# Kernel tuning notes

Measured on AMD Instinct MI355X. Metric: run time of the kernel, lower is better.

## Reference

```python
import math
import jax, jax.numpy as jnp
from jax import lax
import numpy as np

D_MODEL = 1024
BATCH = 8
SEQ = 2048
DEPTH = 1

PLE_DIM = 256
Q_BLOCK = 128

NSA_HEADS = 8
NSA_GROUPS = 2
NSA_HPG = NSA_HEADS // NSA_GROUPS
HEAD_DIM = 64
CMP_BLOCK = 32
CMP_STRIDE = 16
CMP_HIDDEN = 256
SEL_BLOCK = 64
SEL_TOPK = 8
WINDOW = 512
SEL_FORCE = 1.0e4

DIFF_HEADS = 4
DIFF_DH = 64
DIFF_VDIM = 2 * DIFF_DH

PEER_HEADS = 8
PEER_NKEYS = 128
PEER_NEXPERTS = PEER_NKEYS * PEER_NKEYS
PEER_DKEY = 256
PEER_TOPK = 16
PEER_CHUNK = 128

NSA_WIDTH = NSA_HEADS * HEAD_DIM
NSA_KV = NSA_GROUPS * HEAD_DIM
DIFF_QK = DIFF_HEADS * DIFF_DH
DIFF_WIDTH = DIFF_HEADS * DIFF_VDIM
IN_SPLITS = (NSA_WIDTH, 6 * NSA_KV, 3 * NSA_HEADS, 2 * DIFF_QK, 2 * DIFF_QK, DIFF_WIDTH, D_MODEL, D_MODEL)
IN_COLS = NSA_WIDTH + 6 * NSA_KV + 3 * NSA_HEADS + 4 * DIFF_QK + DIFF_WIDTH + 2 * D_MODEL

DEEPNORM_ALPHA = (2.0 * DEPTH) ** 0.25
DEEPNORM_BETA = (8.0 * DEPTH) ** -0.25
NEG = -1.0e30


def alibi_slopes(n):
    return jnp.exp2(-8.0 * jnp.arange(1, n + 1, dtype=jnp.float32) / n)


def layer_norm(x, g, b, eps=1e-5):
    xf = x.astype(jnp.float32)
    mu = jnp.mean(xf, axis=-1, keepdims=True)
    var = jnp.mean(jnp.square(xf - mu), axis=-1, keepdims=True)
    return ((xf - mu) * lax.rsqrt(var + eps) * g.astype(jnp.float32) + b.astype(jnp.float32)).astype(x.dtype)


def masked_softmax(s, mask):
    s = jnp.where(mask, s, NEG)
    m = jnp.max(s, axis=-1, keepdims=True)
    e = jnp.where(mask, jnp.exp(s - m), 0.0)
    return e / jnp.maximum(jnp.sum(e, axis=-1, keepdims=True), 1e-30)


def compress_kv(kv, pos_emb, w1, w2):
    S = kv.shape[2]
    nc = (S - CMP_BLOCK) // CMP_STRIDE + 1
    idx = jnp.arange(nc)[:, None] * CMP_STRIDE + jnp.arange(CMP_BLOCK)[None, :]
    blocks = kv[:, :, idx] + pos_emb
    flat = blocks.reshape(blocks.shape[:3] + (CMP_BLOCK * HEAD_DIM,))
    return jax.nn.gelu(flat @ w1, approximate=False) @ w2


def cmp_to_sel_weights(nc, n_sel):
    c0 = jnp.arange(nc)[:, None] * CMP_STRIDE
    s0 = jnp.arange(n_sel)[None, :] * SEL_BLOCK
    ov = jnp.minimum(c0 + CMP_BLOCK, s0 + SEL_BLOCK) - jnp.maximum(c0, s0)
    return jnp.clip(ov, 0, None).astype(jnp.float32) / CMP_BLOCK


def token_mixers(h, w_in, cmp_pos_k, cmp_pos_v, cmp_k_w1, cmp_k_w2, cmp_v_w1, cmp_v_w2,
                 lam_q1, lam_k1, lam_q2, lam_k2, diff_norm_g, w_branch_nsa, w_branch_diff, w_out, layer_idx):
    B, S, _ = h.shape
    dt = h.dtype
    f32 = jnp.float32
    nq = S // Q_BLOCK
    proj = h @ w_in
    cuts = np.cumsum(IN_SPLITS)[:-1].tolist()
    q_n, kv_n, g_n, q_d, k_d, v_d, gate_a, gate_b = jnp.split(proj, cuts, axis=-1)

    q_n = q_n.reshape(B, S, NSA_GROUPS, NSA_HPG, HEAD_DIM).transpose(0, 2, 3, 1, 4) * (HEAD_DIM ** -0.5)
    kv_n = kv_n.reshape(B, S, 6, NSA_GROUPS, HEAD_DIM).transpose(2, 0, 3, 1, 4)
    k_c, v_c, k_s, v_s, k_w, v_w = [kv_n[j] for j in range(6)]
    kc = compress_kv(k_c, cmp_pos_k, cmp_k_w1, cmp_k_w2)
    vc = compress_kv(v_c, cmp_pos_v, cmp_v_w1, cmp_v_w2)
    nc = kc.shape[2]
    c_end = jnp.arange(nc) * CMP_STRIDE + (CMP_BLOCK - 1)
    n_sel = S // SEL_BLOCK
    k_sel = min(SEL_TOPK, n_sel)
    sel_w = cmp_to_sel_weights(nc, n_sel)
    ks_blk = k_s.reshape(B, NSA_GROUPS, n_sel, SEL_BLOCK, HEAD_DIM)
    vs_blk = v_s.reshape(B, NSA_GROUPS, n_sel, SEL_BLOCK, HEAD_DIM)
    kw_pad = jnp.pad(k_w, ((0, 0), (0, 0), (WINDOW, 0), (0, 0)))
    vw_pad = jnp.pad(v_w, ((0, 0), (0, 0), (WINDOW, 0), (0, 0)))
    gates_n = jax.nn.sigmoid(g_n.reshape(B, nq, Q_BLOCK, NSA_GROUPS, NSA_HPG, 3)).transpose(1, 0, 3, 4, 2, 5)
    slopes_n = alibi_slopes(NSA_HEADS).reshape(NSA_GROUPS, NSA_HPG)[None, :, :, None, None]
    q_n_blk = jnp.moveaxis(q_n.reshape(B, NSA_GROUPS, NSA_HPG, nq, Q_BLOCK, HEAD_DIM), 3, 0)
    bi = jnp.arange(B)[:, None, None, None]
    gi = jnp.arange(NSA_GROUPS)[None, :, None, None]

    q_d = q_d.reshape(B, S, 2, DIFF_HEADS, DIFF_DH) * (DIFF_DH ** -0.5)
    k_d = k_d.reshape(B, S, 2, DIFF_HEADS, DIFF_DH)
    q1_blk = jnp.moveaxis(q_d[:, :, 0].transpose(0, 2, 1, 3).reshape(B, DIFF_HEADS, nq, Q_BLOCK, DIFF_DH), 2, 0)
    q2_blk = jnp.moveaxis(q_d[:, :, 1].transpose(0, 2, 1, 3).reshape(B, DIFF_HEADS, nq, Q_BLOCK, DIFF_DH), 2, 0)
    k1 = k_d[:, :, 0].transpose(0, 2, 1, 3)
    k2 = k_d[:, :, 1].transpose(0, 2, 1, 3)
    v_d = v_d.reshape(B, S, DIFF_HEADS, DIFF_VDIM).transpose(0, 2, 1, 3)
    lam_init = 0.8 - 0.6 * math.exp(-0.3 * layer_idx)
    lam = (jnp.exp(jnp.sum(lam_q1.astype(f32) * lam_k1.astype(f32)))
           - jnp.exp(jnp.sum(lam_q2.astype(f32) * lam_k2.astype(f32))) + lam_init)
    slopes_d = alibi_slopes(DIFF_HEADS)[None, :, None, None]
    key_pos = jnp.arange(S)
    norm_g = diff_norm_g.astype(f32)

    def block(args):
        i, qn, gn, qa, qb = args
        t = i * Q_BLOCK + jnp.arange(Q_BLOCK)
        dist_c = (t[:, None] - c_end[None, :]).astype(f32)
        s = jnp.einsum('bghqd,bgcd->bghqc', qn, kc).astype(f32) - slopes_n * dist_c
        p_cmp = masked_softmax(s, dist_c >= 0)
        o_cmp = jnp.einsum('bghqc,bgcd->bghqd', p_cmp.astype(dt), vc)
        imp = jnp.einsum('bghqc,cj->bgqj', p_cmp, sel_w)
        jb = jnp.arange(n_sel)[None, :]
        cur = (t // SEL_BLOCK)[:, None]
        allowed = jb * SEL_BLOCK <= t[:, None]
        forced = (jb == 0) | (jb == cur) | (jb == cur - 1)
        score = jnp.where(forced, SEL_FORCE, jnp.where(allowed, imp, -SEL_FORCE))
        _, sel = lax.top_k(score, k_sel)
        L = k_sel * SEL_BLOCK
        ks = ks_blk[bi, gi, sel].reshape(B, NSA_GROUPS, Q_BLOCK, L, HEAD_DIM)
        vs = vs_blk[bi, gi, sel].reshape(B, NSA_GROUPS, Q_BLOCK, L, HEAD_DIM)
        pos = (sel[..., None] * SEL_BLOCK + jnp.arange(SEL_BLOCK)).reshape(B, NSA_GROUPS, Q_BLOCK, L)
        dist_s = (t[None, None, :, None] - pos).astype(f32)[:, :, None]
        s = jnp.einsum('bghqd,bgqld->bghql', qn, ks).astype(f32) - slopes_n * dist_s
        o_slc = jnp.einsum('bghql,bgqld->bghqd', masked_softmax(s, dist_s >= 0).astype(dt), vs)
        kw = lax.dynamic_slice_in_dim(kw_pad, i * Q_BLOCK, WINDOW + Q_BLOCK, axis=2)
        vw = lax.dynamic_slice_in_dim(vw_pad, i * Q_BLOCK, WINDOW + Q_BLOCK, axis=2)
        wpos = i * Q_BLOCK - WINDOW + jnp.arange(WINDOW + Q_BLOCK)
        dist_w = t[:, None] - wpos[None, :]
        mask_w = (dist_w >= 0) & (dist_w < WINDOW) & (wpos[None, :] >= 0)
        s = jnp.einsum('bghqd,bgld->bghql', qn, kw).astype(f32) - slopes_n * dist_w.astype(f32)
        o_win = jnp.einsum('bghql,bgld->bghqd', masked_softmax(s, mask_w).astype(dt), vw)
        o_nsa = gn[..., 0:1] * o_cmp + gn[..., 1:2] * o_slc + gn[..., 2:3] * o_win
        o_nsa = o_nsa.transpose(0, 3, 1, 2, 4).reshape(B, Q_BLOCK, NSA_WIDTH)
        dist_d = (t[:, None] - key_pos[None, :]).astype(f32)
        mask_d = dist_d >= 0
        bias = -slopes_d * dist_d
        a1 = masked_softmax(jnp.einsum('bhqd,bhkd->bhqk', qa, k1).astype(f32) + bias, mask_d)
        a2 = masked_softmax(jnp.einsum('bhqd,bhkd->bhqk', qb, k2).astype(f32) + bias, mask_d)
        o = jnp.einsum('bhqk,bhkv->bhqv', (a1 - lam * a2).astype(dt), v_d).astype(f32)
        o = o * lax.rsqrt(jnp.mean(o * o, axis=-1, keepdims=True) + 1e-5) * norm_g * (1.0 - lam_init)
        o_diff = o.astype(dt).transpose(0, 2, 1, 3).reshape(B, Q_BLOCK, DIFF_WIDTH)
        return o_nsa, o_diff

    o_nsa, o_diff = lax.map(block, (jnp.arange(nq), q_n_blk, gates_n, q1_blk, q2_blk))
    o_nsa = jnp.moveaxis(o_nsa, 0, 1).reshape(B, S, NSA_WIDTH)
    o_diff = jnp.moveaxis(o_diff, 0, 1).reshape(B, S, DIFF_WIDTH)
    merged = (jax.nn.sigmoid(gate_a) * (o_nsa @ w_branch_nsa)
              + jax.nn.sigmoid(gate_b) * (o_diff @ w_branch_diff))
    return merged @ w_out


def peer_ffn(h, wq, subkeys1, subkeys2, u_tab, v_tab):
    B, S, D = h.shape
    f32 = jnp.float32
    q = (h @ wq).reshape(B, S, PEER_HEADS, 2, PEER_DKEY // 2)
    s1 = jnp.einsum('bshc,kc->bshk', q[:, :, :, 0], subkeys1).astype(f32)
    s2 = jnp.einsum('bshc,kc->bshk', q[:, :, :, 1], subkeys2).astype(f32)
    v1, i1 = lax.top_k(s1, PEER_TOPK)
    v2, i2 = lax.top_k(s2, PEER_TOPK)
    cand = (v1[..., :, None] + v2[..., None, :]).reshape(B, S, PEER_HEADS, PEER_TOPK * PEER_TOPK)
    cid = (i1[..., :, None] * PEER_NKEYS + i2[..., None, :]).reshape(B, S, PEER_HEADS, PEER_TOPK * PEER_TOPK)
    sc, pick = lax.top_k(cand, PEER_TOPK)
    eid = jnp.take_along_axis(cid, pick, axis=-1)
    g = jax.nn.softmax(sc, axis=-1).astype(h.dtype)
    n_chunk = (B * S) // PEER_CHUNK
    xs = h.reshape(n_chunk, PEER_CHUNK, D)
    es = eid.reshape(n_chunk, PEER_CHUNK, PEER_HEADS, PEER_TOPK)
    gs = g.reshape(n_chunk, PEER_CHUNK, PEER_HEADS, PEER_TOPK)

    def chunk(args):
        xc, ec, gc = args
        u = u_tab[ec]
        v = v_tab[ec]
        a = jax.nn.gelu(jnp.einsum('cd,chkd->chk', xc, u), approximate=False)
        return jnp.einsum('chk,chkd->cd', gc * a, v)

    return lax.map(chunk, (xs, es, gs)).reshape(B, S, D)


def setup_inputs(seed: int = 0) -> dict:
    key = jax.random.key(seed)
    ks = jax.random.split(key, 32)
    f32 = jnp.float32
    L = DEPTH

# ... rest of the reference not shown
```

## Files before the change

kernel.hip:

```cpp
#include <hip/hip_runtime.h>
#include <hip/hip_cooperative_groups.h>
#include <cstdio>
#include <cstring>
namespace cg = cooperative_groups;

#ifndef PHASE_MASK
#define PHASE_MASK 0x7ff
#endif
#ifndef REPEAT_MASK
#define REPEAT_MASK 0
#endif
#ifndef PROBE_SEL
#define PROBE_SEL 3
#endif
#ifndef EXTRA_SYNCS
#define EXTRA_SYNCS 0
#endif
#ifndef MULTI_LAUNCH
#define MULTI_LAUNCH 0
#endif

#define DI __device__ __forceinline__
typedef short bf16x8 __attribute__((ext_vector_type(8)));
typedef short s16x4 __attribute__((ext_vector_type(4)));
// ... 121 lines not shown
#pragma unroll
      for (int i = 0; i < 16; ++i) st[crow_(i, h) * RS + tn * 32 + l32] = acc[tm][tn][i];
    __builtin_amdgcn_s_waitcnt(0xc07f);
    constexpr int C4 = TN * 8;
#pragma unroll
    for (int i = 0; i < (32 * C4) / 64; ++i) {
      const int idx = i * 64 + lane, row = idx / C4, c4 = idx % C4;
      const f32x4 v = *(const f32x4*)(st + row * RS + c4 * 4);
      f(wr * TM * 32 + tm * 32 + row, wc * TN * 32 + c4 * 4, v);
    }
    __builtin_amdgcn_s_waitcnt(0xc07f);
  }
}
template <int TM, int TN, class F>
DI void gemm_epi_cols(f32x16 (&acc)[TM][TN], unsigned char* smem, F f) {
  const int tid = threadIdx.x, lane = tid & 63, w = tid >> 6, wr = w >> 1, wc = w & 1, l32 = lane & 31, h = lane >> 5;
  constexpr int RS = TN * 32 + 4;
  float* st = (float*)smem + w * (32 * RS);
#pragma unroll
  for (int tm = 0; tm < TM; ++tm) {
#pragma unroll
    for (int tn = 0; tn < TN; ++tn)
#pragma unroll
      for (int i = 0; i < 16; ++i) st[crow_(i, h) * RS + tn * 32 + l32] = acc[tm][tn][i];
    __builtin_amdgcn_s_waitcnt(0xc07f);
#pragma unroll
    for (int i = 0; i < TN * 2; ++i) {
      const int idx = i * 64 + lane, col = idx % (TN * 32), rg = idx / (TN * 32);
      float v[8];
#pragma unroll
      for (int r = 0; r < 8; ++r) v[r] = st[(rg * 8 + r) * RS + col];
      f(wr * TM * 32 + tm * 32 + rg * 8, wc * TN * 32 + col, v);
    }
    __builtin_amdgcn_s_waitcnt(0xc07f);
  }
}
template <int TM, int TN>
DI void zero_acc(f32x16 (&acc)[TM][TN]) {
#pragma unroll
  for (int a = 0; a < TM; ++a)
#pragma unroll
    for (int b = 0; b < TN; ++b) acc[a][b] = zero16();
}
DI u32x4 ldg16(const bf16_t* p) { return *(const u32x4*)p; }

DI void transpose_tile(const Params& P, int tile, unsigned char* smem) {
  const int tid = threadIdx.x;
  float* tl = (float*)smem;
  int j = 0;
  while (j + 1 < P.njobs && P.jobs[j + 1].tile0 <= tile) ++j;
  const float* src = P.jobs[j].src; bf16_t* dst = P.jobs[j].dst;
  const int ld = P.jobs[j].ld, col0 = P.jobs[j].col0, ncols = P.jobs[j].ncols, K = P.jobs[j].K;
  const int lt = tile - P.jobs[j].tile0, nkt = K >> 6, nt = lt / nkt, k0 = (lt - nt * nkt) << 6;
  __syncthreads();
#pragma unroll
  for (int i = 0; i < 8; ++i) {
    int idx = tid + i * NTHR, kk = idx >> 6, nn = idx & 63, n = nt * 64 + nn;
    tl[kk * 65 + nn] = (n < ncols) ? src[(size_t)(k0 + kk) * ld + col0 + n] : 0.f;
  }
  __syncthreads();
#pragma unroll
  for (int i = 0; i < 4; ++i) {
    int idx = tid + i * NTHR, nn = idx >> 5, kp = idx & 31;
    *(unsigned*)(dst + (size_t)(nt * 64 + nn) * K + k0 + kp * 2) = pack2(tl[(kp * 2) * 65 + nn], tl[(kp * 2 + 1) * 65 + nn]);
  }
}
DI void phase_prep(const Params& P, unsigned char* smem) {
  const int tid = threadIdx.x;
  for (int tile = blockIdx.x; tile < P.ntiles_early; tile += gridDim.x) transpose_tile(P, tile, smem);
  {
    const float* x = P.in[0]; bf16_t* xb = (bf16_t*)(P.ws + WS_XB);
    for (size_t i = (size_t)blockIdx.x * NTHR + tid; i < (size_t)T * DM / 8; i += (size_t)gridDim.x * NTHR) {
      f32x4 a = *(const f32x4*)(x + i * 8), b = *(const f32x4*)(x + i * 8 + 4);
      *(u32x4*)(xb + i * 8) = cvt8(a, b);
    }
    for (int i = blockIdx.x * NTHR + tid; i < 2 * 16384 / 8; i += gridDim.x * NTHR) {
      const int which = i >> 11, e = (i & 2047) * 8;
      const float* s = P.in[20 + which] + e;
      *(u32x4*)((bf16_t*)(P.ws + (which ? SM_SK2 : SM_SK1)) + e) = cvt8(*(const f32x4*)s, *(const f32x4*)(s + 4));
    }
  }
  if (blockIdx.x < 16) {
    const int which = tid >> 8, n = tid & 255, kb = blockIdx.x * 128;
    const float* pos = P.in[3 + which]; const float* w1 = P.in[which ? 7 : 5];
    float s = 0.f;
    for (int k = kb; k < kb + 128; ++k) s += pos[k] * w1[(size_t)k * 256 + n];
    ((float*)(P.ws + SM_CBIAS))[blockIdx.x * 512 + tid] = s;
  }
  if (blockIdx.x == 16 && tid == 0) {
    float a = 0.f, b = 0.f;
    for (int i = 0; i < 64; ++i) { a += P.in[9][i] * P.in[10][i]; b += P.in[11][i] * P.in[12][i]; }
    *(float*)(P.ws + SM_LAM) = expf(a) - expf(b) + 0.2f;
  }
}

DI void phase_inproj(const Params& P, unsigned char* smem) {
  const bf16_t* xb = (const bf16_t*)(P.ws + WS_XB);
  const bf16_t* wt = (const bf16_t*)(P.ws + WS_WINR);
  bf16_t* proj = (bf16_t*)(P.ws + R_PROJ);
  bf16_t* vT = (bf16_t*)(P.ws + R_VT);
  const int wc = (threadIdx.x >> 6) & 1;
  for (int tile = blockIdx.x; tile < 64 * 12; tile += gridDim.x) {
    const int mt = tile / 12, nt = tile - mt * 12;
    const int m0 = mt * 256, n0 = nt * 256;
    f32x16 acc[2][4]; zero_acc(acc);
    gemm_kloop<2, 4, false>(acc, 16,
      [&](int r, int ko, int kt) { return ldg16(xb + (size_t)(m0 + r) * DM + kt * 64 + ko); },
      [&](int r, int ko, int kt) { return ldg16(wt + (size_t)min(n0 + r, 2943) * DM + kt * 64 + ko); }, smem);
    const int seg = nt * 2 + wc;
    if (seg < 17) {
      const float sc = (seg < 4 || (seg >= 8 && seg < 12)) ? 0.125f : 1.f;
      const bool sg = (seg == 16);
      gemm_epi_rows<2, 4>(acc, smem, [&](int m, int n, f32x4 v) {
        if (sg) { v[0] = sigmoidf_(v[0]); v[1] = sigmoidf_(v[1]); v[2] = sigmoidf_(v[2]); v[3] = sigmoidf_(v[3]); }
        else v *= sc;
        u32x2 o = {pack2(v[0], v[1]), pack2(v[2], v[3])};
        *(u32x2*)(proj + (size_t)(m0 + m) * PJ + n0 + n) = o;
      });
    } else if (seg < 23) {
      gemm_epi_cols<2, 4>(acc, smem, [&](int m, int n, const float (&v)[8]) {
        const int mm = m0 + m, b = mm >> 11, sq = mm & 2047, c = n0 + n - 2176;
        u32x4 o = {pack2(v[0], v[1]), pack2(v[2], v[3]), pack2(v[4], v[5]), pack2(v[6], v[7])};
        *(u32x4*)(vT + ((size_t)(b * 768 + c) * SEQ + sq)) = o;
      });
    }
  }
}

DI void cmp1_tile(const Params& P, int tile, unsigned char* smem) {
  const bf16_t* proj = (const bf16_t*)(P.ws + R_PROJ);
  bf16_t* hid = (bf16_t*)(P.ws + R_HID);
  const float* cb = (const float*)(P.ws + SM_CBIAS);
  {
    const int which = tile >> 4, mt = (tile >> 1) & 7, nt = tile & 1;
    const bf16_t* w1 = (const bf16_t*)(P.ws + (which ? WS_CW1V : WS_CW1K));
    const int colbase = which ? 896 : 512;
    f32x16 acc[2][2]; zero_acc(acc);
    gemm_kloop<2, 2>(acc, 32,
      [&](int r, int ko, int kt) {
        const int m = mt * 256 + r, bg = m >> 7, c = min(m & 127, 126), b = bg >> 1, g = bg & 1;
        return ldg16(proj + (size_t)(b * SEQ + c * 16 + kt) * PJ + colbase + g * 64 + ko); },
      [&](int r, int ko, int kt) { return ldg16(w1 + (size_t)(nt * 128 + r) * 2048 + kt * 64 + ko); }, smem);
    gemm_epi_rows<2, 2>(acc, smem, [&](int m, int n, f32x4 v) {
      const int nn = nt * 128 + n;
      f32x4 bias = {0.f, 0.f, 0.f, 0.f};
#pragma unroll
      for (int j = 0; j < 16; ++j) bias += *(const f32x4*)(cb + j * 512 + which * 256 + nn);
      v += bias;
      u32x2 o = {pack2(geluf_(v[0]), geluf_(v[1])), pack2(geluf_(v[2]), geluf_(v[3]))};
      *(u32x2*)(hid + ((size_t)which * 2048 + mt * 256 + m) * 256 + nn) = o;
    });
  }
}
DI void phase_cmp2(const Params& P, unsigned char* smem) {
  const bf16_t* hid = (const bf16_t*)(P.ws + R_HID);
  bf16_t* kc = (bf16_t*)(P.ws + R_KC);
  bf16_t* vcT = (bf16_t*)(P.ws + R_VCT);
  for (int tile = blockIdx.x; tile < 16; tile += gridDim.x) {
    const int which = tile >> 3, mt = tile & 7;
    const bf16_t* w2 = (const bf16_t*)(P.ws + (which ? SM_CW2V : SM_CW2K));
    f32x16 acc[2][1]; zero_acc(acc);
    gemm_kloop<2, 1>(acc, 4,
      [&](int r, int ko, int kt) { return ldg16(hid + ((size_t)which * 2048 + mt * 256 + r) * 256 + kt * 64 + ko); },
      [&](int r, int ko, int kt) { return ldg16(w2 + (size_t)r * 256 + kt * 64 + ko); }, smem);
    gemm_epi<2, 1>(acc, [&](int m, int n, float v0, float v1, float v2, float v3) {
      const int mm = mt * 256 + m, bg = mm >> 7, c = mm & 127;
      if (which == 0) {
        bf16_t* d = kc + ((size_t)bg * 128 + c) * 64 + n;
        d[0] = f2bf(v0); d[64] = f2bf(v1); d[128] = f2bf(v2); d[192] = f2bf(v3);
      } else {
        u32x2 v = {pack2(v0, v1), pack2(v2, v3)};
        *(u32x2*)(vcT + ((size_t)bg * 64 + n) * 128 + c) = v;
      }
    });
  }
}

DI int crow(int i, int h) { return (i & 3) + 8 * (i >> 2) + 4 * h; }
DI bf16x8 pack8(const f32x16& x, int s) {
  u32x4 p;
  p[0] = pack2(x[8 * s + 0], x[8 * s + 1]); p[1] = pack2(x[8 * s + 2], x[8 * s + 3]);
  p[2] = pack2(x[8 * s + 4], x[8 * s + 5]); p[3] = pack2(x[8 * s + 6], x[8 * s + 7]);
  return __builtin_bit_cast(bf16x8, p);
}
DI void qk64(f32x16* s, const unsigned char* sK, int rstride, const bf16x8 (&q)[4], int l32, int h) {
#pragma unroll
  for (int kt = 0; kt < 2; ++kt) {
    s[kt] = zero16();
#pragma unroll
    for (int ks = 0; ks < 4; ++ks) {
      bf16x8 a = *(const bf16x8*)(sK + (kt * 32 + l32) * rstride + (ks * 2 + h) * 16);
      s[kt] = MFMA(a, q[ks], s[kt]);
    }
  }
}
template <int NDV>
DI void pv64(f32x16 (&o)[NDV], const f32x16* p, const unsigned char* sV, int rstride, int kofs, int l32, int h) {
#pragma unroll
  for (int ks = 0; ks < 4; ++ks) {
    bf16x8 pb = pack8(p[ks >> 1], ks & 1);
#pragma unroll
    for (int dvt = 0; dvt < NDV; ++dvt) {
      const unsigned char* r = sV + (dvt * 32 + l32) * rstride + (kofs + ks * 16 + 4 * h) * 2;
      s16x4 lo = *(const s16x4*)r, hi = *(const s16x4*)(r + 16);
      bf16x8 a = __builtin_shufflevector(lo, hi, 0, 1, 2, 3, 4, 5, 6, 7);
      o[dvt] = MFMA(a, pb, o[dvt]);
    }
  }
}
template <int NDV>
DI void softmax64(f32x16 (&s)[2], float& m, float& l, f32x16 (&o)[NDV], int t, int kbase, float slope2, bool masked, bool sel, int hi, int h) {
  const float c0 = slope2 * (float)(kbase + 4 * h);
  const f32x2 B0 = {0.f, slope2}, B1 = {2.f * slope2, 3.f * slope2};
  const f32x2 L2 = {1.44269504f, 1.44269504f};
#pragma unroll
  for (int kt = 0; kt < 2; ++kt)
#pragma unroll
    for (int g = 0; g < 4; ++g) {
      const float A = fmaf(slope2, (float)(kt * 32 + 8 * g), c0);
      const f32x2 Av = {A, A};
      f32x2 v0 = {s[kt][4 * g], s[kt][4 * g + 1]}, v1 = {s[kt][4 * g + 2], s[kt][4 * g + 3]};
      v0 = __builtin_elementwise_fma(v0, L2, Av + B0);
      v1 = __builtin_elementwise_fma(v1, L2, Av + B1);
      s[kt][4 * g] = v0[0]; s[kt][4 * g + 1] = v0[1]; s[kt][4 * g + 2] = v1[0]; s[kt][4 * g + 3] = v1[1];
    }
  if (masked) {
    const int tr = t - kbase - 4 * h;
    const unsigned hie = sel ? (unsigned)hi : 0u;
#pragma unroll
    for (int kt = 0; kt < 2; ++kt)
#pragma unroll
      for (int i = 0; i < 16; ++i) {
        const int K = kt * 32 + (i & 3) + 8 * (i >> 2);
        s[kt][i] = ((unsigned)(tr - K) < hie) ? s[kt][i] : NEGBIG;
      }
  }
  float mx = NEGBIG;
#pragma unroll
  for (int kt = 0; kt < 2; ++kt)
#pragma unroll
    for (int i = 0; i < 16; i += 2) mx = fmaxf(fmaxf(s[kt][i], s[kt][i + 1]), mx);
  mx = fmaxf(mx, __shfl_xor(mx, 32));
  const bool need = mx > m + 8.f;
  if (__builtin_amdgcn_ballot_w64(need) != 0ull) {
    const float mn = need ? mx : m;
    const float alpha = __builtin_amdgcn_exp2f(m - mn);
    l *= alpha;
#pragma unroll
    for (int d = 0; d < NDV; ++d) o[d] *= alpha;
    m = mn;
  }
  const f32x2 mv = {m, m};
  f32x2 ls2 = {0.f, 0.f};
#pragma unroll
  for (int kt = 0; kt < 2; ++kt)
#pragma unroll
    for (int i = 0; i < 16; i += 2) {
      const f32x2 d = f32x2{s[kt][i], s[kt][i + 1]} - mv;
      const f32x2 e = {__builtin_amdgcn_exp2f(d[0]), __builtin_amdgcn_exp2f(d[1])};
      s[kt][i] = e[0]; s[kt][i + 1] = e[1];
      ls2 += e;
    }
  l += ls2[0] + ls2[1];
}

DI void nsa_item(const Params& P, int item, unsigned char* smem) {
  const int tid = threadIdx.x, lane = tid & 63, w = __builtin_amdgcn_readfirstlane(tid >> 6), l32 = lane & 31, h = lane >> 5;
  const int qb = item & 31, bg = item >> 5, b = bg >> 1, g = bg & 1;
  const int hw = w & 3, qt = w >> 2, head = g * 4 + hw;
  const int q64 = qt * 32 + l32, t = qb * 64 + q64;
  const size_t token = (size_t)b * SEQ + t;
  const float slope = exp2f(-(float)(head + 1));
  const float slope2 = slope * 1.44269504f;
  const bf16_t* proj = (const bf16_t*)(P.ws + R_PROJ);
  const bf16_t* vT = (const bf16_t*)(P.ws + R_VT);
  unsigned char* sK = smem;
  unsigned char* sV = smem + 18432;
  float* imp = (float*)(smem + 36864);
  unsigned* umask = (unsigned*)(smem + 36864 + 8448);

  bf16x8 q[4];
#pragma unroll
  for (int ks = 0; ks < 4; ++ks) q[ks] = *(const bf16x8*)(proj + token * PJ + head * 64 + ks * 16 + h * 8);
  const float g0 = __uint_as_float((unsigned)proj[token * PJ + 2048 + head * 3 + 0] << 16);
  const float g1 = __uint_as_float((unsigned)proj[token * PJ + 2048 + head * 3 + 1] << 16);
  const float g2 = __uint_as_float((unsigned)proj[token * PJ + 2048 + head * 3 + 2] << 16);

  __syncthreads();
  for (int i = tid; i < 64 * 33; i += NTHR) imp[i] = 0.f;
  if (tid == 0) *umask = 0u;
  {
    const bf16_t* kc = (const bf16_t*)(P.ws + R_KC) + (size_t)bg * 128 * 64;
    const bf16_t* vc = (const bf16_t*)(P.ws + R_VCT) + (size_t)bg * 64 * 128;
#pragma unroll
    for (int i = 0; i < 2; ++i) {
      int c = tid + i * NTHR;
      *(u32x4*)(sK + (c >> 3) * 144 + (c & 7) * 16) = ldg16(kc + (c >> 3) * 64 + (c & 7) * 8);
      *(u32x4*)(sV + (c >> 4) * 272 + (c & 15) * 16) = ldg16(vc + (c >> 4) * 128 + (c & 15) * 8);
    }
  }
  __syncthreads();
  f32x16 comb[2];
  {
    f32x16 sc[4];
    qk64(sc, sK, 144, q, l32, h);
    qk64(sc + 2, sK + 64 * 144, 144, q, l32, h);
    float mx = NEGBIG;
#pragma unroll
    for (int kt = 0; kt < 4; ++kt)
#pragma unroll
      for (int i = 0; i < 16; ++i) {
        const int c = kt * 32 + crow(i, h);
        const int dist = t - (c * 16 + 31);
        const float r = (dist >= 0) ? sc[kt][i] - slope * (float)dist : NEGBIG;
        sc[kt][i] = r;
        mx = fmaxf(mx, r);
      }
    mx = fmaxf(mx, __shfl_xor(mx, 32));
    float ls = 0.f;
#pragma unroll
    for (int kt = 0; kt < 4; ++kt)
#pragma unroll
      for (int i = 0; i < 16; ++i) {
        const float r = (sc[kt][i] > -1.0e29f) ? __expf(sc[kt][i] - mx) : 0.f;
        sc[kt][i] = r;
        ls += r;
      }
    ls += __shfl_xor(ls, 32);
    const float inv = 1.f / fmaxf(ls, 1.0e-30f);
#pragma unroll
// ... 29 lines not shown
        v = nv; vi = ni;
      }
    }
#pragma unroll
    for (int k = 0; k < 5; ++k) if (ti[k] >= 0) mask |= (1u << ti[k]);
  }
  {
    unsigned um = mask;
#pragma unroll
    for (int off = 32; off >= 1; off >>= 1) um |= (unsigned)__shfl_xor((int)um, off);
    if (lane == 0) atomicOr(umask, um);
  }
  __syncthreads();
  const unsigned un = *umask;
#pragma unroll 1
  for (int br = 0; br < 2; ++br) {
    const int kcol = (br == 0 ? 640 : 768) + g * 64;
    const int vrow = (br == 0 ? 0 : 128) + g * 64;
    const int j0 = (br == 0) ? 0 : max(0, cur - 8);
    const int hi = (br == 0) ? 0x7fffffff : 512;
    const unsigned upto = (cur >= 31) ? 0xffffffffu : ((2u << cur) - 1u);
    unsigned tmask = (br == 0) ? (un & upto) : (upto & ~((1u << j0) - 1u));
    float m = MINIT, l = 0.f;
    f32x16 o[2]; o[0] = zero16(); o[1] = zero16();
    const int lr = tid >> 3, lpart = tid & 7;
    const bf16_t* kbase = proj + ((size_t)b * SEQ + lr) * PJ + kcol + lpart * 8;
    const bf16_t* vbase = vT + ((size_t)(b * 768 + vrow + lr) * SEQ + lpart * 8);
    u32x4 rk, rv;
    int j = __builtin_ctz(tmask); tmask &= tmask - 1;
    rk = ldg16(kbase + (size_t)j * 64 * PJ); rv = ldg16(vbase + j * 64);
    __syncthreads();
    *(u32x4*)(sK + lr * 144 + lpart * 16) = rk; *(u32x4*)(sK + 9216 + lr * 144 + lpart * 16) = rv;
    __syncthreads();
    int st = 0;
#pragma unroll 1
    while (true) {
      const bool more = (tmask != 0u);
      int jn = 0;
      if (more) { jn = __builtin_ctz(tmask); tmask &= tmask - 1; rk = ldg16(kbase + (size_t)jn * 64 * PJ); rv = ldg16(vbase + jn * 64); }
      const unsigned char* cK = sK + st * 18432;
      f32x16 sc2[2];
      qk64(sc2, cK, 144, q, l32, h);
      const bool sel = (br == 0) ? (((mask >> j) & 1u) != 0u) : true;
      const int tw0 = qb * 64 + qt * 32;
      const bool fast = (br == 0) ? (j < cur && __builtin_amdgcn_ballot_w64(!sel) == 0ull)
                                  : (j * 64 + 63 <= tw0 && j * 64 >= tw0 + 31 - 511);
      softmax64<2>(sc2, m, l, o, t, j * 64, slope2, !fast, sel, hi, h);
      pv64<2>(o, sc2, cK + 9216, 144, 0, l32, h);
      if (!more) break;
      unsigned char* nK = sK + (st ^ 1) * 18432;
      *(u32x4*)(nK + lr * 144 + lpart * 16) = rk; *(u32x4*)(nK + 9216 + lr * 144 + lpart * 16) = rv;
      __syncthreads();
      st ^= 1; j = jn;
    }
    l += __shfl_xor(l, 32);
    const float scl = (br == 0 ? g1 : g2) / fmaxf(l, 1.0e-30f);
    comb[0] += o[0] * scl; comb[1] += o[1] * scl;
  }
  bf16_t* on = (bf16_t*)(P.ws + R_ONSA) + token * 512 + head * 64;
#pragma unroll
  for (int dvt = 0; dvt < 2; ++dvt)
#pragma unroll
    for (int gq = 0; gq < 4; ++gq) {
      u32x2 v = {pack2(comb[dvt][4 * gq], comb[dvt][4 * gq + 1]), pack2(comb[dvt][4 * gq + 2], comb[dvt][4 * gq + 3])};
      *(u32x2*)(on + dvt * 32 + 8 * gq + 4 * h) = v;
    }
}

DI void diff_item(const Params& P, int item, unsigned char* smem) {
  const int tid = threadIdx.x, lane = tid & 63, w = __builtin_amdgcn_readfirstlane(tid >> 6), l32 = lane & 31, h = lane >> 5;
  const int qb = item & 15, bh = item >> 4, b = bh >> 2, head = bh & 3;
  const int map = w >> 2, qt = w & 3;
  const int t = qb * 128 + qt * 32 + l32;
  const size_t token = (size_t)b * SEQ + t;
  const float slope2 = exp2f(-2.f * (float)(head + 1)) * 1.44269504f;
  const bf16_t* proj = (const bf16_t*)(P.ws + R_PROJ);
  const bf16_t* vT = (const bf16_t*)(P.ws + R_VT);
  unsigned char* sK1 = smem; unsigned char* sK2 = smem + 9216; unsigned char* sV = smem + 18432;
  bf16x8 q[4];
#pragma unroll
  for (int ks = 0; ks < 4; ++ks) q[ks] = *(const bf16x8*)(proj + token * PJ + 1024 + map * 256 + head * 64 + ks * 16 + h * 8);
  float m = MINIT, l = 0.f;
  f32x16 o[4];
#pragma unroll
  for (int d = 0; d < 4; ++d) o[d] = zero16();
  const int tmax_w = qb * 128 + qt * 32 + 31;
  const int lr = tid >> 3, lpart = tid & 7;
  const bf16_t* kbase = proj + ((size_t)b * SEQ + lr) * PJ + 1536 + head * 64 + lpart * 8;
  const bf16_t* vbase0 = vT + ((size_t)(b * 768 + 256 + head * 128 + lr) * SEQ + lpart * 8);
  const bf16_t* vbase1 = vbase0 + (size_t)64 * SEQ;
  const int nj = 2 * qb + 2;
#pragma unroll 1
  for (int j = 0; j < nj; ++j) {
    __syncthreads();
    {
      const size_t ko = (size_t)j * 64 * PJ; const int vo = j * 64;
      const u32x4 rk1 = ldg16(kbase + ko), rk2 = ldg16(kbase + ko + 256), rv0 = ldg16(vbase0 + vo), rv1 = ldg16(vbase1 + vo);
      *(u32x4*)(sK1 + lr * 144 + lpart * 16) = rk1; *(u32x4*)(sK2 + lr * 144 + lpart * 16) = rk2;
      *(u32x4*)(sV + lr * 144 + lpart * 16) = rv0; *(u32x4*)(sV + (64 + lr) * 144 + lpart * 16) = rv1;
    }
    __syncthreads();
    if (j * 64 <= tmax_w) {
      f32x16 sc2[2];
      qk64(sc2, map ? sK2 : sK1, 144, q, l32, h);
      softmax64<4>(sc2, m, l, o, t, j * 64, slope2, !(j * 64 + 63 <= tmax_w - 31), true, 0x7fffffff, h);
      pv64<4>(o, sc2, sV, 144, 0, l32, h);
    }
  }
  l += __shfl_xor(l, 32);
  const float inv = 1.f / fmaxf(l, 1.0e-30f);
  __syncthreads();
  float* ex = (float*)smem;
  if (map == 1) {
#pragma unroll
    for (int d = 0; d < 4; ++d)
#pragma unroll
      for (int i = 0; i < 16; ++i) ex[(qt * 64 + d * 16 + i) * 64 + lane] = o[d][i] * inv;
  }
  __syncthreads();
  if (map == 0) {
    const float lam = __uint_as_float(__hip_atomic_load((const unsigned*)(P.ws + SM_LAM), __ATOMIC_RELAXED, __HIP_MEMORY_SCOPE_AGENT));
    float ss = 0.f;
#pragma unroll
    for (int d = 0; d < 4; ++d)
#pragma unroll
      for (int i = 0; i < 16; ++i) {
        const float v = o[d][i] * inv - lam * ex[(qt * 64 + d * 16 + i) * 64 + lane];
        o[d][i] = v; ss += v * v;
      }
    ss += __shfl_xor(ss, 32);
    const float r = rsqrtf(ss * (1.f / 128.f) + 1.0e-5f) * 0.8f;
    const float* ng = P.in[13];
    bf16_t* od = (bf16_t*)(P.ws + R_ODIFF) + token * 512 + head * 128;
#pragma unroll
    for (int d = 0; d < 4; ++d)
#pragma unroll
      for (int gq = 0; gq < 4; ++gq) {
        const int dv = d * 32 + 8 * gq + 4 * h;
        const f32x4 gg = *(const f32x4*)(ng + dv);
        u32x2 v = {pack2(o[d][4 * gq] * r * gg[0], o[d][4 * gq + 1] * r * gg[1]), pack2(o[d][4 * gq + 2] * r * gg[2], o[d][4 * gq + 3] * r * gg[3])};
        *(u32x2*)(od + dv) = v;
      }
  }
}

DI void fp8_conv_item(const Params& P, int item);
#ifndef ATTN_SEL
#define ATTN_SEL 3
#endif
DI void phase_queue(const Params& P, unsigned char* smem, unsigned* qctr, const bool dyn) {
  const int ng = (P.ntiles_t - P.ntiles_early + 7) >> 3;
  const int nm = 512 + ng;
  const int total = 32 + 512 + nm;
  volatile int* sidx = (volatile int*)(smem + LDS_GEMM + 32);
  int idx = blockIdx.x;
  while (true) {
    if (dyn) {
      __syncthreads();
      if (threadIdx.x == 0) *sidx = (int)__hip_atomic_fetch_add(qctr, 1u, __ATOMIC_RELAXED, __HIP_MEMORY_SCOPE_AGENT);
      __syncthreads();
      idx = *sidx;
    }
    if (idx >= total) break;
    if (idx < 32) cmp1_tile(P, idx, smem);
    else {
      const int j = idx - 32;
      int kind, it;
      if (j < 1024) { kind = j & 1; it = j >> 1; } else { kind = 1; it = j - 512; }
      if (kind == 0) {
        if (ATTN_SEL & 1) { const int bh = it & 31, qb = 15 - (it >> 5); diff_item(P, bh * 16 + qb, smem); }
      } else if (it < 512) fp8_conv_item(P, it);
      else {
        const int t0 = P.ntiles_early + (it - 512) * 8;
        for (int tt = t0; tt < min(t0 + 8, P.ntiles_t); ++tt) transpose_tile(P, tt, smem);
      }
    }
    if (!dyn) idx += gridDim.x;
  }
}
DI void phase_nsa(const Params& P, unsigned char* smem, unsigned* qctr, const bool dyn) {
  volatile int* sidx = (volatile int*)(smem + LDS_GEMM + 32);
  int idx = blockIdx.x;
  if (!(ATTN_SEL & 2)) return;
  while (true) {
    if (dyn) {
      __syncthreads();
      if (threadIdx.x == 0) *sidx = (int)__hip_atomic_fetch_add(qctr, 1u, __ATOMIC_RELAXED, __HIP_MEMORY_SCOPE_AGENT);
      __syncthreads();
      idx = *sidx;
    }
    if (idx >= 512) break;
    const int bg = idx & 15, qb = 31 - (idx >> 4);
    nsa_item(P, bg * 32 + qb, smem);
    if (!dyn) idx += gridDim.x;
  }
}

DI void phase_merge(const Params& P, unsigned char* smem) {
  const bf16_t* xb = (const bf16_t*)(P.ws + WS_XB);
  const bf16_t* wg = (const bf16_t*)(P.ws + WS_WGATE);
  const bf16_t* wbn = (const bf16_t*)(P.ws + WS_WBN);
  const bf16_t* wbd = (const bf16_t*)(P.ws + WS_WBD);
  const bf16_t* onsa = (const bf16_t*)(P.ws + R_ONSA);
  const bf16_t* odiff = (const bf16_t*)(P.ws + R_ODIFF);
  bf16_t* merged = (bf16_t*)(P.ws + R_MERGED);
#pragma unroll 1
  for (int tile = blockIdx.x; tile < 64 * 8; tile += gridDim.x) {
    const int mt = tile >> 3, nt = tile & 7, m0 = mt * 256, n0 = nt * 128;
    unsigned resp[2][2][8];
    unsigned gp[2][2][8];
    f32x16 va[2][2];
#pragma unroll
    for (int br = 0; br < 2; ++br) {
      zero_acc(va);
      const bf16_t* wgb = wg + (size_t)br * 1024 * DM;
      gemm_kloop<2, 2, false>(va, 16,
        [&](int r, int ko, int kt) { return ldg16(xb + (size_t)(m0 + r) * DM + kt * 64 + ko); },
        [&](int r, int ko, int kt) { return ldg16(wgb + (size_t)(n0 + r) * DM + kt * 64 + ko); }, smem);
#pragma unroll
      for (int tm = 0; tm < 2; ++tm)
#pragma unroll
        for (int tn = 0; tn < 2; ++tn)
#pragma unroll
          for (int i = 0; i < 8; ++i) gp[tm][tn][i] = pack2(sigmoidf_(va[tm][tn][2 * i]), sigmoidf_(va[tm][tn][2 * i + 1]));
      zero_acc(va);
      const bf16_t* oa = br ? odiff : onsa; const bf16_t* wb = br ? wbd : wbn;
      gemm_kloop<2, 2, false>(va, 8,
        [&](int r, int ko, int kt) { return ldg16(oa + (size_t)(m0 + r) * 512 + kt * 64 + ko); },
        [&](int r, int ko, int kt) { return ldg16(wb + (size_t)(n0 + r) * 512 + kt * 64 + ko); }, smem);
#pragma unroll
      for (int tm = 0; tm < 2; ++tm)
#pragma unroll
        for (int tn = 0; tn < 2; ++tn)
#pragma unroll
          for (int i = 0; i < 8; ++i) {
            const float p0 = bflo(gp[tm][tn][i]) * va[tm][tn][2 * i], p1 = bfhi(gp[tm][tn][i]) * va[tm][tn][2 * i + 1];
            if (br == 0) resp[tm][tn][i] = pack2(p0, p1);
            else { va[tm][tn][2 * i] = bflo(resp[tm][tn][i]) + p0; va[tm][tn][2 * i + 1] = bfhi(resp[tm][tn][i]) + p1; }
          }
    }
    gemm_epi_rows<2, 2>(va, smem, [&](int m, int n, f32x4 v) {
      u32x2 o = {pack2(v[0], v[1]), pack2(v[2], v[3])};
      *(u32x2*)(merged + (size_t)(m0 + m) * DM + n0 + n) = o;
    });
  }
}
DI void phase_outproj(const Params& P, unsigned char* smem) {
  const bf16_t* merged = (const bf16_t*)(P.ws + R_MERGED);
  const bf16_t* wo = (const bf16_t*)(P.ws + WS_WOUT);
  const float* x = P.in[0];
  for (int tile = blockIdx.x; tile < 64 * 8; tile += gridDim.x) {
    const int mt = tile >> 3, nt = tile & 7, m0 = mt * 256, n0 = nt * 128;
    f32x16 acc[2][2]; zero_acc(acc);
    gemm_kloop<2, 2>(acc, 16,
      [&](int r, int ko, int kt) { return ldg16(merged + (size_t)(m0 + r) * DM + kt * 64 + ko); },
      [&](int r, int ko, int kt) { return ldg16(wo + (size_t)(n0 + r) * DM + kt * 64 + ko); }, smem);
    gemm_epi_rows<2, 2>(acc, smem, [&](int m, int n, f32x4 v) {
      const size_t o = (size_t)(m0 + m) * DM + n0 + n;
      const f32x4 xv = *(const f32x4*)(x + o);
      *(f32x4*)(P.out + o) = xv * LN_ALPHA + v;
    });
  }
}
DI float wave_sum(float v) {
#pragma unroll
  for (int off = 32; off >= 1; off >>= 1) v += __shfl_xor(v, off);
  return v;
}
DI void phase_ln1(const Params& P) {
  const int tid = threadIdx.x, lane = tid & 63, w = tid >> 6;
  const float* gam = P.in[17]; const float* bet = P.in[18];
  bf16_t* hb = (bf16_t*)(P.ws + WS_XB);
  for (int row = blockIdx.x * 8 + w; row < T; row += gridDim.x * 8) {
    const float* r = P.out + (size_t)row * DM;
    f32x4 v[4];
    v[0] = *(const f32x4*)(r + lane * 8); v[1] = *(const f32x4*)(r + lane * 8 + 4); v[2] = *(const f32x4*)(r + 512 + lane * 8); v[3] = *(const f32x4*)(r + 512 + lane * 8 + 4);
    float s = 0.f;
#pragma unroll
    for (int i = 0; i < 4; ++i) s += v[i][0] + v[i][1] + v[i][2] + v[i][3];
    const float mu = wave_sum(s) * (1.f / 1024.f);
    float ss = 0.f;
#pragma unroll
    for (int i = 0; i < 4; ++i)
#pragma unroll
      for (int k = 0; k < 4; ++k) { const float d = v[i][k] - mu; ss += d * d; }
    const float rs = rsqrtf(wave_sum(ss) * (1.f / 1024.f) + 1.0e-5f);
#pragma unroll
    for (int i = 0; i < 4; ++i) {
      const int c = (i >> 1) * 512 + lane * 8 + (i & 1) * 4;
      const f32x4 gg = *(const f32x4*)(gam + c), bb = *(const f32x4*)(bet + c);
#pragma unroll
      for (int k = 0; k < 4; ++k) v[i][k] = (v[i][k] - mu) * rs * gg[k] + bb[k];
    }
    *(u32x4*)(hb + (size_t)row * DM + lane * 8) = cvt8(v[0], v[1]);
    *(u32x4*)(hb + (size_t)row * DM + 512 + lane * 8) = cvt8(v[2], v[3]);
  }
}

DI void fp8_conv_item(const Params& P, int item) {
  const int tid = threadIdx.x, lane = tid & 63, w = tid >> 6;
  for (int rr_ = 0; rr_ < 8; ++rr_) {
    const int row = item * 64 + w * 8 + rr_;
    const int which = row >> 14, rr = row & 16383;
    const float* sp = P.in[22 + which] + (size_t)rr * DM + lane * 16;
    f32x4 a[4];
#pragma unroll
    for (int i = 0; i < 4; ++i) a[i] = *(const f32x4*)(sp + i * 4);
    float mx = 0.f;
#pragma unroll
    for (int i = 0; i < 4; ++i)
#pragma unroll
      for (int k = 0; k < 4; ++k) mx = fmaxf(mx, fabsf(a[i][k]));
#pragma unroll
    for (int off = 32; off >= 1; off >>= 1) mx = fmaxf(mx, __shfl_xor(mx, off));
    const float sc = mx > 0.f ? 256.f / mx : 1.f;
    u32x4 o;
#pragma unroll
    for (int i = 0; i < 4; ++i) {
      int wd = 0;
      wd = __builtin_amdgcn_cvt_pk_fp8_f32(a[i][0] * sc, a[i][1] * sc, wd, false);
      wd = __builtin_amdgcn_cvt_pk_fp8_f32(a[i][2] * sc, a[i][3] * sc, wd, true);
      o[i] = (unsigned)wd;
    }
    *(u32x4*)(P.ws + (which ? R_VB8 : R_UB8) + (size_t)rr * 1024 + lane * 16) = o;
    if (lane == 0) ((float*)(P.ws + R_USC))[row] = mx > 0.f ? mx * (1.f / 256.f) : 1.f;
  }
}

DI void bubble16(float (&tv)[16], float v) {
#pragma unroll
// ... 259 lines not shown
        *(f32x4*)(r + i * 4) = o[i];
      }
      *(u32x4*)(hb + (size_t)(tok0 + tk) * DM + lane * 16) = cvt8(o[0], o[1]);
      *(u32x4*)(hb + (size_t)(tok0 + tk) * DM + lane * 16 + 8) = cvt8(o[2], o[3]);
    }
  }
}

DI void phase_final(const Params& P, unsigned char* smem, const bool dry) {
  const bf16_t* hb = (const bf16_t*)(P.ws + WS_XB);
  const bf16_t* wpg = (const bf16_t*)(P.ws + WS_WPG);
  const bf16_t* wpp = (const bf16_t*)(P.ws + WS_WPP);
  const float* pp = P.in[1];
  for (int tile = blockIdx.x; tile < 64 * 8; tile += gridDim.x) {
    const int mt = tile >> 3, nt = tile & 7, m0 = mt * 256, n0 = nt * 128;
    f32x16 ag[2][2], ap[2][2]; zero_acc(ag); zero_acc(ap);
    gemm_kloop<2, 2>(ag, 16,
      [&](int r, int ko, int kt) { return ldg16(hb + (size_t)(m0 + r) * DM + kt * 64 + ko); },
      [&](int r, int ko, int kt) { return ldg16(wpg + (size_t)(n0 + r) * DM + kt * 64 + ko); }, smem);
    gemm_kloop<2, 2>(ap, 4,
      [&](int r, int ko, int kt) { const float* s = pp + (size_t)(m0 + r) * 256 + kt * 64 + ko; return cvt8(*(const f32x4*)s, *(const f32x4*)(s + 4)); },
      [&](int r, int ko, int kt) { return ldg16(wpp + (size_t)(n0 + r) * 256 + kt * 64 + ko); }, smem);
#pragma unroll
    for (int tm = 0; tm < 2; ++tm)
#pragma unroll
      for (int tn = 0; tn < 2; ++tn)
#pragma unroll
        for (int i = 0; i < 16; ++i) ag[tm][tn][i] = sigmoidf_(ag[tm][tn][i]) * ap[tm][tn][i];
    gemm_epi_rows<2, 2>(ag, smem, [&](int m, int n, f32x4 v) {
      const size_t o = (size_t)(m0 + m) * DM + n0 + n;
      const f32x4 hv = *(const f32x4*)(P.out + o);
      float* dst = dry ? (float*)(P.ws + WS_R + 32 * MiB) : P.out;
      *(f32x4*)(dst + o) = hv + v;
    });
  }
}

#define XB_TMO      128
#define XB_XCNT(j)  (256  + 64 * (j))
#define XB_XSUB(j)  (1280 + 64 * (j))
#define XB_XGEN(j)  (2304 + 64 * (j))
#define XB_TOP      3328
#define XB_TOPGEN   3392
#define XCD_BAR_WORDS 3456
#define XB_SPIN_CAP (1u << 18)
#define LAS __attribute__((address_space(3)))

__device__ __forceinline__ unsigned xb_ld(unsigned* p)              { return __hip_atomic_load(p, __ATOMIC_RELAXED, __HIP_MEMORY_SCOPE_AGENT); }
__device__ __forceinline__ unsigned xb_add(unsigned* p, unsigned v) { return __hip_atomic_fetch_add(p, v, __ATOMIC_RELAXED, __HIP_MEMORY_SCOPE_AGENT); }
__device__ __forceinline__ unsigned xb_xcc_id() { return (unsigned)__builtin_amdgcn_s_getreg((3 << 11) | 20) & 0xFu; }
#define XB_SPIN(cond, bar) do { unsigned _sp = 0; while (cond) { __builtin_amdgcn_s_sleep(1); \
    if ((++_sp & 255u) == 0u) { if (xb_ld(&(bar)[XB_TMO])) break; if (_sp > XB_SPIN_CAP) { atomicAdd(&(bar)[XB_TMO], 1u); break; } } } } while (0)

struct XcdBarrier {
    unsigned* bar; unsigned x;
    volatile LAS unsigned* st;
};

__device__ __forceinline__ XcdBarrier xcd_barrier_post(unsigned* bar, volatile LAS unsigned* st) {
    XcdBarrier b; b.bar = bar; b.x = xb_xcc_id(); b.st = st;
    if (threadIdx.x == 0) (void)xb_add(&bar[XB_XCNT(b.x)], 1u);
    return b;
}
__device__ __forceinline__ void xcd_barrier_complete(unsigned* bar, unsigned x, unsigned& nloc, unsigned& nx) {
    const unsigned G = gridDim.x * gridDim.y * gridDim.z;
    unsigned sum, cnt, mine, sp = 0u;
    for (;;) {
        sum = 0u; cnt = 0u; mine = 0u;
#pragma unroll
        for (unsigned j = 0; j < 16; ++j) { const unsigned c = xb_ld(&bar[XB_XCNT(j)]); sum += c; cnt += (c > 0u) ? 1u : 0u; mine = (j == x) ? c : mine; }
        if (sum == G) break;
        __builtin_amdgcn_s_sleep(1);
        if ((++sp & 255u) == 0u) { if (xb_ld(&bar[XB_TMO])) break; if (sp > XB_SPIN_CAP) { atomicAdd(&bar[XB_TMO], 1u); break; } }
    }
    nloc = mine > 0u ? mine : 1u; nx = cnt > 0u ? cnt : 1u;
}

__device__ __forceinline__ void xcd_barrier(const XcdBarrier& b) {
    asm volatile("s_waitcnt vmcnt(0)" ::: "memory");
    __syncthreads();
    if (threadIdx.x == 0) {
        unsigned* bar = b.bar;
        __builtin_amdgcn_s_waitcnt(0);
        unsigned nloc = b.st[0], nx = b.st[1];
        if (nloc == 0u) { xcd_barrier_complete(bar, b.x, nloc, nx); b.st[0] = nloc; b.st[1] = nx; }
        const unsigned old = xb_add(&bar[XB_XSUB(b.x)], 1u);
        const unsigned gen = old / nloc;
        if (old + 1u == (gen + 1u) * nloc) {
            __builtin_amdgcn_fence(__ATOMIC_RELEASE, "agent");
            asm volatile("s_waitcnt vmcnt(0)" ::: "memory");
            const unsigned og = xb_add(&bar[XB_TOP], 1u);
            const unsigned tg = og / nx;
            if (og + 1u == (tg + 1u) * nx) xb_add(&bar[XB_TOPGEN], 1u);
            else XB_SPIN(xb_ld(&bar[XB_TOPGEN]) == tg, bar);
            __builtin_amdgcn_fence(__ATOMIC_ACQUIRE, "agent");
            xb_add(&bar[XB_XGEN(b.x)], 1u);
            asm volatile("s_waitcnt vmcnt(0)" ::: "memory");
        } else {
            XB_SPIN(xb_ld(&bar[XB_XGEN(b.x)]) == gen, bar);
            __builtin_amdgcn_fence(__ATOMIC_ACQUIRE, "agent");
            asm volatile("s_waitcnt vmcnt(0)" ::: "memory");
        }
    }
    __syncthreads();
}


DI void grid_barrier(unsigned* ctr, unsigned target) {
  asm volatile("s_waitcnt vmcnt(0)" ::: "memory");
  __syncthreads();
  if (threadIdx.x == 0) {
    __builtin_amdgcn_fence(__ATOMIC_RELEASE, "agent");
    asm volatile("s_waitcnt vmcnt(0)" ::: "memory");
    __hip_atomic_fetch_add(ctr, 1u, __ATOMIC_RELAXED, __HIP_MEMORY_SCOPE_AGENT);
    unsigned sp = 0;
    while (__hip_atomic_load(ctr, __ATOMIC_RELAXED, __HIP_MEMORY_SCOPE_AGENT) < target) {
      __builtin_amdgcn_s_sleep(1);
      if (++sp > (1u << 24)) break;
    }
    __builtin_amdgcn_fence(__ATOMIC_ACQUIRE, "agent");
    asm volatile("s_waitcnt vmcnt(0)" ::: "memory");
  }
  __syncthreads();
}

__global__ void __launch_bounds__(NTHR) mk_fwd(Params P) {
  extern __shared__ __attribute__((aligned(16))) unsigned char smem[];
  cg::grid_group grid = cg::this_grid();
  unsigned* bar_ctr = (unsigned*)(P.ws + SM_BAR);
  if (P.ph_lo > 1000) grid.sync();
  XcdBarrier xb;
  {
    volatile LAS unsigned* stw = (volatile LAS unsigned*)(smem + LDS_GEMM);
    if (threadIdx.x == 0) { stw[0] = 0u; stw[1] = 0u; stw[2] = 0u; stw[3] = 0u; }
    __syncthreads();
    if (P.ph_hi - P.ph_lo > 1) xb = xcd_barrier_post(bar_ctr, stw);
    else { xb.bar = bar_ctr; xb.x = 0; xb.st = stw; }
  }
  if ((PHASE_MASK & (1 << 0)) && P.ph_lo <= 0 && 0 < P.ph_hi) {
    if (P.ph_lo < 0) xcd_barrier(xb);
    for (int rep = 0; rep < (((REPEAT_MASK >> 0) & 1) ? 2 : 1); ++rep) phase_prep(P, smem);
    asm volatile("" ::: "memory");
  }
  if ((PHASE_MASK & (1 << 1)) && P.ph_lo <= 1 && 1 < P.ph_hi) {
    if (P.ph_lo < 1) xcd_barrier(xb);
    for (int rep = 0; rep < (((REPEAT_MASK >> 1) & 1) ? 2 : 1); ++rep) phase_inproj(P, smem);
    asm volatile("" ::: "memory");
  }
  if ((PHASE_MASK & (1 << 2)) && P.ph_lo <= 2 && 2 < P.ph_hi) {
    if (P.ph_lo < 2) xcd_barrier(xb);
    phase_queue(P, smem, bar_ctr + 8, (P.ph_hi - P.ph_lo) > 1);
    asm volatile("" ::: "memory");
  }
  if ((PHASE_MASK & (1 << 3)) && P.ph_lo <= 3 && 3 < P.ph_hi) {
    if (P.ph_lo < 3) xcd_barrier(xb);
    for (int rep = 0; rep < (((REPEAT_MASK >> 3) & 1) ? 2 : 1); ++rep) phase_cmp2(P, smem);
    asm volatile("" ::: "memory");
  }
  if ((PHASE_MASK & (1 << 4)) && P.ph_lo <= 4 && 4 < P.ph_hi) {
    if (P.ph_lo < 4) xcd_barrier(xb);
    phase_nsa(P, smem, bar_ctr + 9, (P.ph_hi - P.ph_lo) > 1);
    asm volatile("" ::: "memory");
  }
  if ((PHASE_MASK & (1 << 5)) && P.ph_lo <= 5 && 5 < P.ph_hi) {
    if (P.ph_lo < 5) xcd_barrier(xb);
    for (int rep = 0; rep < (((REPEAT_MASK >> 5) & 1) ? 2 : 1); ++rep) phase_merge(P, smem);
    asm volatile("" ::: "memory");
  }
  if ((PHASE_MASK & (1 << 6)) && P.ph_lo <= 6 && 6 < P.ph_hi) {
    if (P.ph_lo < 6) xcd_barrier(xb);
    for (int rep = 0; rep < (((REPEAT_MASK >> 6) & 1) ? 2 : 1); ++rep) phase_outproj(P, smem);
    asm volatile("" ::: "memory");
  }
  if ((PHASE_MASK & (1 << 7)) && P.ph_lo <= 7 && 7 < P.ph_hi) {
    if (P.ph_lo < 7) xcd_barrier(xb);
    for (int rep = 0; rep < (((REPEAT_MASK >> 7) & 1) ? 2 : 1); ++rep) phase_ln1(P);
    asm volatile("" ::: "memory");
  }
  if ((PHASE_MASK & (1 << 8)) && P.ph_lo <= 8 && 8 < P.ph_hi) {
    if (P.ph_lo < 8) xcd_barrier(xb);
    for (int rep = 0; rep < (((REPEAT_MASK >> 8) & 1) ? 2 : 1); ++rep) phase_route(P, smem);
    asm volatile("" ::: "memory");
  }
  if ((PHASE_MASK & (1 << 9)) && P.ph_lo <= 9 && 9 < P.ph_hi) {
    if (P.ph_lo < 9) xcd_barrier(xb);
    for (int rep = 0; rep < (((REPEAT_MASK >> 9) & 1) ? 2 : 1); ++rep) phase_gather(P, smem);
    asm volatile("" ::: "memory");
  }
  if ((PHASE_MASK & (1 << 10)) && P.ph_lo <= 10 && 10 < P.ph_hi) {
    if (P.ph_lo < 10) xcd_barrier(xb);
    for (int rep = 0; rep < (((REPEAT_MASK >> 10) & 1) ? 2 : 1); ++rep) phase_final(P, smem, (((REPEAT_MASK >> 10) & 1) != 0) && rep == 0);
    for (int xs = 0; xs < EXTRA_SYNCS; ++xs) xcd_barrier(xb);
    asm volatile("" ::: "memory");
  }
}

static void add_job(Params& p, const float* src, size_t dst_off, int ld, int col0, int ncols, int npad, int K) {
  TJob& j = p.jobs[p.njobs++];
  j.src = src; j.dst = (bf16_t*)(p.ws + dst_off); j.ld = ld; j.col0 = col0; j.ncols = ncols; j.npad = npad; j.K = K; j.tile0 = p.ntiles_t;
  p.ntiles_t += (npad / 64) * (K / 64);
}

extern "C" void kernel_launch(void* const* d_in, const int* in_sizes, int n_in, void* d_out, int out_size, void* d_ws, size_t ws_size, hipStream_t stream) {
  static int grid = 0;
  if (grid == 0) {
    int dev = 0, cus = 0, per_cu = 0;
    hipGetDevice(&dev);
    hipDeviceGetAttribute(&cus, hipDeviceAttributeMultiprocessorCount, dev);
    hipFuncSetAttribute((const void*)mk_fwd, hipFuncAttributeMaxDynamicSharedMemorySize, LDS_BYTES);
    hipOccupancyMaxActiveBlocksPerMultiprocessor(&per_cu, (const void*)mk_fwd, NTHR, LDS_BYTES);
    if (per_cu < 1) { fprintf(stderr, "occupancy query returned %d\n", per_cu); per_cu = 1; }
    grid = cus * per_cu;
    (void)hipGetLastError();
  }
  Params p;
  memset(&p, 0, sizeof(p));
  for (int i = 0; i < 28; ++i) p.in[i] = (const float*)d_in[i];
  p.out = (float*)d_out; p.ws = (unsigned char*)d_ws;
  const float* w_in = p.in[2];
  const size_t e2 = 2;
  add_job(p, w_in, WS_WINR + e2 * 0 * 1024, 4888, 0, 512, 512, 1024);
  add_job(p, w_in, WS_WINR + e2 * 512 * 1024, 4888, 512, 128, 128, 1024);
  add_job(p, w_in, WS_WINR + e2 * 640 * 1024, 4888, 768, 128, 128, 1024);
  add_job(p, w_in, WS_WINR + e2 * 768 * 1024, 4888, 1024, 128, 128, 1024);
  add_job(p, w_in, WS_WINR + e2 * 896 * 1024, 4888, 640, 128, 128, 1024);
  add_job(p, w_in, WS_WINR + e2 * 1024 * 1024, 4888, 1304, 512, 512, 1024);
  add_job(p, w_in, WS_WINR + e2 * 1536 * 1024, 4888, 1816, 512, 512, 1024);
  add_job(p, w_in, WS_WINR + e2 * 2048 * 1024, 4888, 1280, 24, 128, 1024);
  add_job(p, w_in, WS_WINR + e2 * 2176 * 1024, 4888, 896, 128, 128, 1024);
  add_job(p, w_in, WS_WINR + e2 * 2304 * 1024, 4888, 1152, 128, 128, 1024);
  add_job(p, w_in, WS_WINR + e2 * 2432 * 1024, 4888, 2328, 512, 512, 1024);
  add_job(p, p.in[5], WS_CW1K, 256, 0, 256, 256, 2048);
  add_job(p, p.in[7], WS_CW1V, 256, 0, 256, 256, 2048);
  add_job(p, p.in[6], SM_CW2K, 64, 0, 64, 64, 256);
  add_job(p, p.in[8], SM_CW2V, 64, 0, 64, 64, 256);
  p.ntiles_early = p.ntiles_t;
  add_job(p, w_in, WS_WGATE, 4888, 2840, 2048, 2048, 1024);
  add_job(p, p.in[14], WS_WBN, 1024, 0, 1024, 1024, 512);
  add_job(p, p.in[15], WS_WBD, 1024, 0, 1024, 1024, 512);
  add_job(p, p.in[16], WS_WOUT, 1024, 0, 1024, 1024, 1024);
  add_job(p, p.in[19], WS_WQ, 2048, 0, 2048, 2048, 1024);
  add_job(p, p.in[27], WS_WPG, 1024, 0, 1024, 1024, 1024);
  add_job(p, p.in[26], WS_WPP, 1024, 0, 1024, 1024, 256);
#if MULTI_LAUNCH
  for (int ph = 0; ph < NPHASE; ++ph) {
    p.ph_lo = ph; p.ph_hi = ph + 1;
    hipLaunchKernelGGL(mk_fwd, dim3(grid), dim3(NTHR), LDS_BYTES, stream, p);
  }
#else
  p.ph_lo = 0; p.ph_hi = NPHASE;
  (void)hipMemsetAsync((char*)d_ws + SM_BAR, 0, XCD_BAR_WORDS * 4, stream);
  void* args[] = {&p};
  hipError_t e = hipLaunchCooperativeKernel((const void*)mk_fwd, dim3(grid), dim3(NTHR), args, LDS_BYTES, stream);
  if (e != hipSuccess) fprintf(stderr, "cooperative launch failed: %s (grid %d)\n", hipGetErrorString(e), grid);
#endif
}
```

Measured before the change: 1.334 ms.

## Fuse cmp2 into queue phase using per-tile completion counters instead of grid barrier

Eliminates the separate grid-wide barrier before the second compression GEMM phase when running in fused multi-phase mode. Each cmp1 tile signals a per-output-tile done counter with release semantics. After draining the work queue, blocks 0-15 spin on their counters and then compute the corresponding cmp2 tile. This removes one full barrier, but adds spin-waiting and depends on counter memory being zeroed and indexed correctly.

```diff
diff --git a/kernel.hip b/kernel.hip
--- a/kernel.hip
+++ b/kernel.hip
@@ -297,11 +297,11 @@
     });
   }
 }
-DI void phase_cmp2(const Params& P, unsigned char* smem) {
+DI void cmp2_tile(const Params& P, int tile, unsigned char* smem) {
   const bf16_t* hid = (const bf16_t*)(P.ws + R_HID);
   bf16_t* kc = (bf16_t*)(P.ws + R_KC);
   bf16_t* vcT = (bf16_t*)(P.ws + R_VCT);
-  for (int tile = blockIdx.x; tile < 16; tile += gridDim.x) {
+  {
     const int which = tile >> 3, mt = tile & 7;
     const bf16_t* w2 = (const bf16_t*)(P.ws + (which ? SM_CW2V : SM_CW2K));
     f32x16 acc[2][1]; zero_acc(acc);
@@ -321,6 +321,9 @@
   }
 }
 
+DI void phase_cmp2(const Params& P, unsigned char* smem) {
+  for (int tile = blockIdx.x; tile < 16; tile += gridDim.x) cmp2_tile(P, tile, smem);
+}
 DI int crow(int i, int h) { return (i & 3) + 8 * (i >> 2) + 4 * h; }
 DI bf16x8 pack8(const f32x16& x, int s) {
   u32x4 p;
@@ -656,6 +659,7 @@
   const int ng = (P.ntiles_t - P.ntiles_early + 7) >> 3;
   const int nm = 512 + ng;
   const int total = 32 + 512 + nm;
+  unsigned* done = qctr + 8;
   volatile int* sidx = (volatile int*)(smem + LDS_GEMM + 32);
   int idx = blockIdx.x;
   while (true) {
@@ -666,8 +670,18 @@
       idx = *sidx;
     }
     if (idx >= total) break;
-    if (idx < 32) cmp1_tile(P, idx, smem);
-    else {
+    if (idx < 32) {
+      cmp1_tile(P, idx, smem);
+      if (dyn) {
+        asm volatile("s_waitcnt vmcnt(0)" ::: "memory");
+        __syncthreads();
+        if (threadIdx.x == 0) {
+          __builtin_amdgcn_fence(__ATOMIC_RELEASE, "agent");
+          asm volatile("s_waitcnt vmcnt(0)" ::: "memory");
+          __hip_atomic_fetch_add(&done[(idx >> 4) * 8 + ((idx >> 1) & 7)], 1u, __ATOMIC_RELAXED, __HIP_MEMORY_SCOPE_AGENT);
+        }
+      }
+    } else {
       const int j = idx - 32;
       int kind, it;
       if (j < 1024) { kind = j & 1; it = j >> 1; } else { kind = 1; it = j - 512; }
@@ -680,6 +694,18 @@
       }
     }
     if (!dyn) idx += gridDim.x;
+  }
+  asm volatile("" ::: "memory");
+  if (dyn && blockIdx.x < 16) {
+    const int ct = blockIdx.x;
+    if (threadIdx.x == 0) {
+      unsigned sp = 0;
+      while (__hip_atomic_load(&done[ct], __ATOMIC_RELAXED, __HIP_MEMORY_SCOPE_AGENT) < 2u) { __builtin_amdgcn_s_sleep(2); if (++sp > (1u << 22)) break; }
+      __builtin_amdgcn_fence(__ATOMIC_ACQUIRE, "agent");
+      asm volatile("s_waitcnt vmcnt(0)" ::: "memory");
+    }
+    __syncthreads();
+    cmp2_tile(P, ct, smem);
   }
 }
 DI void phase_nsa(const Params& P, unsigned char* smem, unsigned* qctr, const bool dyn) {
@@ -1245,7 +1271,7 @@
     phase_queue(P, smem, bar_ctr + 8, (P.ph_hi - P.ph_lo) > 1);
     asm volatile("" ::: "memory");
   }
-  if ((PHASE_MASK & (1 << 3)) && P.ph_lo <= 3 && 3 < P.ph_hi) {
+  if ((PHASE_MASK & (1 << 3)) && P.ph_lo <= 3 && 3 < P.ph_hi && (P.ph_hi - P.ph_lo) <= 1) {
     if (P.ph_lo < 3) xcd_barrier(xb);
     for (int rep = 0; rep < (((REPEAT_MASK >> 3) & 1) ? 2 : 1); ++rep) phase_cmp2(P, smem);
     asm volatile("" ::: "memory");
```

New measurement: 1.325 ms. About the same (-0.7%).
